# Kernel tuning notes

Hardware: AMD Instinct MI355X
Metric: run time of the kernel (lower is better)

The kernel has to match this reference:

```python
import math
import jax, jax.numpy as jnp
from jax import lax
import numpy as np

D_MODEL = 2048
BATCH = 4
SEQ = 4096
DEPTH = 4

MIX_WIDTH = D_MODEL // 2
N_BRANCH = 4
Q_BLOCK = 128
DA_QK_DIM = 64
DA_V_DIM = 2 * DA_QK_DIM
DA_HEADS = MIX_WIDTH // DA_V_DIM
HG_DK = 128
HG_DV = 128
HG_HEADS = MIX_WIDTH // HG_DK
HG_CHUNK = 64
RW_HEAD = 64
RW_HEADS = MIX_WIDTH // RW_HEAD
RW_W_RANK = 64
RW_A_RANK = 64
RW_V_RANK = 32
RW_LN_EPS = 64e-5
SB_DIM = 128
SB_HEADS = MIX_WIDTH // SB_DIM
REL_BUCKETS = 32
REL_MAX_DIST = 128
LN_EPS = 1e-5
RMS_EPS = 1e-6
DEEPNORM_ALPHA = (2 * DEPTH) ** 0.25
DEEPNORM_BETA = (8 * DEPTH) ** -0.25

RW_MIX = 3 * MIX_WIDTH + RW_W_RANK + RW_A_RANK
COL_SIZES = (
    DA_HEADS * 2 * DA_QK_DIM, DA_HEADS * 2 * DA_QK_DIM, DA_HEADS * DA_V_DIM, MIX_WIDTH,
    HG_HEADS * HG_DK, HG_HEADS * HG_DK, HG_HEADS * HG_DV, MIX_WIDTH,
    RW_MIX, MIX_WIDTH,
    SB_HEADS * SB_DIM, SB_HEADS * SB_DIM, SB_HEADS * SB_DIM, MIX_WIDTH,
    N_BRANCH * D_MODEL,
)
IN_COLS = sum(COL_SIZES)
SPLIT_POINTS = tuple(int(c) for c in np.cumsum(COL_SIZES)[:-1])
RW_SPLITS = (MIX_WIDTH, 2 * MIX_WIDTH, 3 * MIX_WIDTH, 3 * MIX_WIDTH + RW_W_RANK)
MERGE_SPLITS = tuple(D_MODEL * i for i in range(1, N_BRANCH))


def layer_norm(x, g, b, eps=LN_EPS):
    xf = x.astype(jnp.float32)
    mu = jnp.mean(xf, -1, keepdims=True)
    var = jnp.mean(jnp.square(xf - mu), -1, keepdims=True)
    return ((xf - mu) * lax.rsqrt(var + eps) * g + b).astype(x.dtype)


def rms_norm(x, g, eps=RMS_EPS):
    xf = x.astype(jnp.float32)
    return (xf * lax.rsqrt(jnp.mean(xf * xf, -1, keepdims=True) + eps) * g).astype(x.dtype)


def token_shift(z):
    return jnp.pad(z[:, :-1], ((0, 0), (1, 0), (0, 0)))


def t5_bucket(dist):
    max_exact = REL_BUCKETS // 2
    n = jnp.maximum(dist, 0)
    nf = jnp.maximum(n, 1).astype(jnp.float32)
    large = max_exact + (jnp.log(nf / max_exact) / math.log(REL_MAX_DIST / max_exact)
                         * (REL_BUCKETS - max_exact)).astype(jnp.int32)
    large = jnp.minimum(large, REL_BUCKETS - 1)
    return jnp.where(n < max_exact, n, large)


def diff_attention(q, k, v, rel_table, lam, subln_g, layer):
    B, S, H, _, Dk = q.shape
    Dv = v.shape[-1]
    lam_init = 0.8 - 0.6 * math.exp(-0.3 * layer)
    lamf = lam.astype(jnp.float32)
    lam_full = jnp.exp(jnp.sum(lamf[0] * lamf[1])) - jnp.exp(jnp.sum(lamf[2] * lamf[3])) + lam_init
    nb = S // Q_BLOCK
    qb = q.reshape(B, nb, Q_BLOCK, H, 2, Dk).transpose(1, 0, 2, 3, 4, 5)
    kpos = jnp.arange(S)
    scale = Dk ** -0.5

    def block(args):
        qi, bi = args
        qpos = bi * Q_BLOCK + jnp.arange(Q_BLOCK)
        dist = qpos[:, None] - kpos[None, :]
        bias = rel_table[t5_bucket(dist)].astype(jnp.float32).transpose(2, 0, 1)
        s = jnp.einsum('bqhmd,bkhmd->bhmqk', qi, k).astype(jnp.float32) * scale + bias[None, :, None]
        s = jnp.where((dist >= 0)[None, None, None], s, -jnp.inf)
        p = jax.nn.softmax(s, axis=-1)
        a = p[:, :, 0] - lam_full * p[:, :, 1]
        return jnp.einsum('bhqk,bkhd->bqhd', a.astype(v.dtype), v)

    o = lax.map(block, (qb, jnp.arange(nb)))
    o = o.transpose(1, 0, 2, 3, 4).reshape(B, S, H, Dv)
    o = rms_norm(o, subln_g) * (1.0 - lam_init)
    return o.reshape(B, S, H * Dv)


def hgrn2_chunked(q, log_f, k, i):
    B, S, H, Dk = q.shape
    Dv = i.shape[-1]
    nc = S // HG_CHUNK
    f32 = jnp.float32

    def to_chunks(t):
        return t.astype(f32).reshape(B, nc, HG_CHUNK, H, t.shape[-1]).transpose(1, 0, 3, 2, 4)

    causal = jnp.tril(jnp.ones((HG_CHUNK, HG_CHUNK), dtype=bool))[:, :, None]

    def step(state, xs):
        qc, lfc, kc, ic = xs
        b = jnp.cumsum(lfc, axis=2)
        inter = jnp.einsum('bhcd,bhde->bhce', qc * jnp.exp(b), state)
        diff = b[:, :, :, None, :] - b[:, :, None, :, :]
        decay = jnp.exp(jnp.where(causal, diff, -jnp.inf))
        scores = jnp.sum(qc[:, :, :, None, :] * decay * kc[:, :, None, :, :], axis=-1)
        intra = jnp.einsum('bhts,bhse->bhte', scores, ic)
        b_last = b[:, :, -1:, :]
        state = (jnp.exp(b_last[:, :, 0, :])[..., None] * state
                 + jnp.einsum('bhsd,bhse->bhde', kc * jnp.exp(b_last - b), ic))
        return state, inter + intra

    state0 = jnp.zeros((B, H, Dk, Dv), f32)
    _, o = lax.scan(step, state0, (to_chunks(q), to_chunks(log_f), to_chunks(k), to_chunks(i)))
    return o.transpose(1, 0, 3, 2, 4).reshape(B, S, H, Dv)


def rwkv7_scan(r, w, k, v, a, b):
    B, S, H, N = r.shape

    def step(state, xs):
        rt, wt, kt, vt, at, bt = xs
        sa = jnp.einsum('bhvk,bhk->bhv', state, at)
        state = state * wt[:, :, None, :] + sa[..., None] * bt[:, :, None, :] + vt[..., None] * kt[:, :, None, :]
        return state, jnp.einsum('bhvk,bhk->bhv', state, rt)

    xs = tuple(t.transpose(1, 0, 2, 3) for t in (r, w, k, v, a, b))
    _, o = lax.scan(step, jnp.zeros((B, H, N, N), jnp.float32), xs)
    return o.transpose(1, 0, 2, 3)


def rwkv7_branch(zm, zg, v_gate_logit, v_first, mu, w0, w2, a0, a2, k_k, k_a, r_k, lnx_g, lnx_b):
    B, S, _ = zm.shape
    dt = zm.dtype
    f32 = jnp.float32
    zm = (zm + (token_shift(zm) - zm) * mu).astype(f32)
    r, k, v, wd, ad = jnp.split(zm, RW_SPLITS, axis=-1)
    w_log = -jax.nn.softplus(-(w0 + jnp.tanh(wd) @ w2)) - 0.5
    decay = jnp.exp(-jnp.exp(w_log))
    a = jax.nn.sigmoid(a0 + ad @ a2)
    if v_first is None:
        v_first = v
    else:
        v = v + (v_first - v) * jax.nn.sigmoid(v_gate_logit.astype(f32))

    def hd(t):
        return t.reshape(B, S, RW_HEADS, RW_HEAD)

    kk = hd(k * k_k)
    kk = kk / jnp.maximum(jnp.sqrt(jnp.sum(kk * kk, -1, keepdims=True)), 1e-12)
    k = k * (1.0 + (a - 1.0) * k_a)
    rh, kh, vh, ah = hd(r), hd(k), hd(v), hd(a)
    o = rwkv7_scan(rh, hd(decay), kh, vh, -kk, kk * ah)
    mu_o = jnp.mean(o, -1, keepdims=True)
    var_o = jnp.mean(jnp.square(o - mu_o), -1, keepdims=True)
    g_h = lnx_g.reshape(RW_HEADS, RW_HEAD)
    b_h = lnx_b.reshape(RW_HEADS, RW_HEAD)
    o = (o - mu_o) * lax.rsqrt(var_o + RW_LN_EPS) * g_h + b_h
    o = o + jnp.sum(rh * kh * r_k, -1, keepdims=True) * vh
    y = o.reshape(B, S, MIX_WIDTH).astype(dt) * jax.nn.silu(zg)
    return y, v_first


def stick_breaking_attention(q, k, v):
    B, S, H, D = q.shape
    nb = S // Q_BLOCK
    qb = q.reshape(B, nb, Q_BLOCK, H, D).transpose(1, 0, 2, 3, 4)
    kpos = jnp.arange(S)
    scale = D ** -0.5

    def block(args):
        qi, bi = args
        qpos = bi * Q_BLOCK + jnp.arange(Q_BLOCK)
        strict = (qpos[:, None] > kpos[None, :])[None, None]
        z = jnp.einsum('bqhd,bkhd->bhqk', qi, k).astype(jnp.float32) * scale
        log_beta = jax.nn.log_sigmoid(z)
        log_keep = jnp.where(strict, jax.nn.log_sigmoid(-z), 0.0)
        between = lax.cumsum(log_keep, axis=3, reverse=True) - log_keep
        wgt = jnp.where(strict, jnp.exp(log_beta + between), 0.0)
        return jnp.einsum('bhqk,bkhd->bqhd', wgt.astype(v.dtype), v)

    o = lax.map(block, (qb, jnp.arange(nb)))
    return o.transpose(1, 0, 2, 3, 4).reshape(B, S, H * D)


def setup_inputs(seed: int = 0) -> dict:
    key = jax.random.key(seed)
    ks = jax.random.split(key, 32)
    nrm = jax.random.normal
    f32 = jnp.float32
    L1 = DEPTH - 1
    return {
        'x': nrm(ks[0], (BATCH, SEQ, D_MODEL), f32),
        'w_in': nrm(ks[1], (DEPTH, D_MODEL, IN_COLS), f32) * D_MODEL ** -0.5,
        'rel_bias': nrm(ks[2], (REL_BUCKETS, DA_HEADS), f32) * 0.5,
        'da_lambda': nrm(ks[3], (DEPTH, 4, DA_QK_DIM), f32) * 0.1,
        'da_subln': 1.0 + 0.02 * nrm(ks[4], (DEPTH, DA_V_DIM), f32),
        'hg_lower': nrm(ks[5], (DEPTH, HG_HEADS * HG_DK), f32) * 0.5,
        'hg_norm': 1.0 + 0.02 * nrm(ks[6], (DEPTH, HG_DV), f32),
        'rw_mu': jax.random.uniform(ks[7], (DEPTH, RW_MIX), f32),
        'rw_w0': jax.random.uniform(ks[8], (DEPTH, MIX_WIDTH), f32, -6.0, -1.0),
        'rw_w2': nrm(ks[9], (DEPTH, RW_W_RANK, MIX_WIDTH), f32) * 0.1 * RW_W_RANK ** -0.5,
        'rw_a0': nrm(ks[10], (DEPTH, MIX_WIDTH), f32) * 0.1,
        'rw_a2': nrm(ks[11], (DEPTH, RW_A_RANK, MIX_WIDTH), f32) * 0.5 * RW_A_RANK ** -0.5,
        'rw_v1': nrm(ks[12], (L1, D_MODEL, RW_V_RANK), f32) * D_MODEL ** -0.5,
        'rw_v_mu': jax.random.uniform(ks[13], (L1, RW_V_RANK), f32),
        'rw_v0': 1.0 + 0.1 * nrm(ks[14], (L1, MIX_WIDTH), f32),
        'rw_v2': nrm(ks[15], (L1, RW_V_RANK, MIX_WIDTH), f32) * 0.5 * RW_V_RANK ** -0.5,
        'rw_kk': 0.85 + 0.05 * nrm(ks[16], (DEPTH, MIX_WIDTH), f32),
        'rw_ka': 1.0 + 0.05 * nrm(ks[17], (DEPTH, MIX_WIDTH), f32),
        'rw_rk': nrm(ks[18], (DEPTH, RW_HEADS, RW_HEAD), f32) * 0.1,
        'rw_lnx_g': 1.0 + 0.02 * nrm(ks[19], (DEPTH, MIX_WIDTH), f32),
        'rw_lnx_b': 0.02 * nrm(ks[20], (DEPTH, MIX_WIDTH), f32),
        'w_branch': nrm(ks[21], (DEPTH, N_BRANCH, MIX_WIDTH, D_MODEL), f32) * MIX_WIDTH ** -0.5,
        'w_out': nrm(ks[22], (DEPTH, D_MODEL, D_MODEL), f32) * D_MODEL ** -0.5 * DEEPNORM_BETA,
        'ln_g': 1.0 + 0.02 * nrm(ks[23], (DEPTH, D_MODEL), f32),
        'ln_b': 0.02 * nrm(ks[24], (DEPTH, D_MODEL), f32),
    }


def reference(x, w_in, rel_bias, da_lambda, da_subln, hg_lower, hg_norm, rw_mu, rw_w0, rw_w2, rw_a0,
              rw_a2, rw_v1, rw_v_mu, rw_v0, rw_v2, rw_kk, rw_ka, rw_rk, rw_lnx_g, rw_lnx_b,
              w_branch, w_out, ln_g, ln_b):
    B, S, _ = x.shape
    f32 = jnp.float32
    lbs = jnp.cumsum(jax.nn.softmax(hg_lower.astype(f32), axis=0), axis=0)
    lbs = lbs - lbs[0:1]
    h = x
    v_first = None
    for l in range(DEPTH):
        z = h @ w_in[l]
        (a_q, a_k, a_v, a_g, h_q, h_f, h_i, h_g, r_mix, r_g,
         s_q, s_k, s_v, s_g, m_g) = jnp.split(z, SPLIT_POINTS, axis=-1)

        y_a = diff_attention(a_q.reshape(B, S, DA_HEADS, 2, DA_QK_DIM), a_k.reshape(B, S, DA_HEADS, 2, DA_QK_DIM),
                             a_v.reshape(B, S, DA_HEADS, DA_V_DIM), rel_bias, da_lambda[l], da_subln[l], l)
        y_a = y_a * jax.nn.silu(a_g)

        lb = lbs[l]
        zf = h_f.astype(f32)
# ... rest of the reference not shown
```

## Files before the change

kernel.hip:

```cpp
#ifdef EMU
#include "emu.h"
#else
#include <hip/hip_runtime.h>
#include <cstdio>
#include <cstdint>
#endif

#ifndef CFG_D_MODEL
#define CFG_D_MODEL 2048
#endif
#ifndef CFG_BATCH
#define CFG_BATCH 4
#endif
#ifndef CFG_SEQ
#define CFG_SEQ 4096
#endif
#ifndef CFG_DEPTH
#define CFG_DEPTH 4
#endif
constexpr int D = CFG_D_MODEL, NB = CFG_BATCH, S = CFG_SEQ, L = CFG_DEPTH, MIX = D / 2, M = NB * S;
constexpr int AH = MIX / 128, HH = MIX / 128, RH = MIX / 64, SH = MIX / 128;
constexpr int RW_MIX = 3 * MIX + 128;
constexpr int C_AQ = 0, C_AK = MIX, C_AV = 2 * MIX, C_AG = 3 * MIX, C_HQ = 4 * MIX, C_HF = 5 * MIX, C_HI = 6 * MIX, C_HG = 7 * MIX;
constexpr int C_RM = 8 * MIX, C_RG = C_RM + RW_MIX, C_SQ = C_RG + MIX, C_SK = C_SQ + MIX, C_SV = C_SK + MIX, C_SG = C_SV + MIX, C_MG = C_SG + MIX;
// ... 524 lines not shown
        for (int i = 0; i < 16; ++i) o[db][i] = 0.f;
    float mrun = -INFINITY, lrun = 0.f;
    const int nkt = (q0 + 128) / 64;
    KVRegs rg; load_kv(rg, Z, rowb, C_AK + h * 128, C_AV + h * 128, tid);
    store_kv(rg, lds, tid);
    if (nkt > 1) load_kv(rg, Z, rowb + 64, C_AK + h * 128, C_AV + h * 128, tid);
    __syncthreads();
    for (int kt = 0; kt < nkt; ++kt) {
        const int k0 = kt * 64; const lptr buf = lds + (kt & 1) * ATT_BUF;
        if (kt + 1 < nkt) store_kv(rg, lds + ((kt + 1) & 1) * ATT_BUF, tid);
        if (kt + 2 < nkt) load_kv(rg, Z, rowb + k0 + 128, C_AK + h * 128, C_AV + h * 128, tid);
        if (k0 <= qw0 + 31) {
            const bool two = (k0 + 32 <= qw0 + 31);
            const bool far = (qw0 - (k0 + 63) >= 128);
            const float cinit = far ? BT[128] : 0.f;
            f32x16 sc0, sc1;
#pragma unroll
            for (int i = 0; i < 16; ++i) { sc0[i] = cinit; sc1[i] = cinit; }
            { bf16x8 kf0[4], kf1[4];
#pragma unroll
              for (int ds = 0; ds < 4; ++ds) { kf0[ds] = *(const LAS bf16x8*)(buf + ATT_K_OFF + r * ATT_KSTR + mp * 128 + ds * 32 + hh * 16); kf1[ds] = *(const LAS bf16x8*)(buf + ATT_K_OFF + (32 + r) * ATT_KSTR + mp * 128 + ds * 32 + hh * 16); }
              SCHED_FENCE();
#pragma unroll
              for (int ds = 0; ds < 4; ++ds) { sc0 = MFMA32(kf0[ds], qf[ds], sc0); if (two) sc1 = MFMA32(kf1[ds], qf[ds], sc1); } }
            if (!far) {
#pragma unroll
                for (int i = 0; i < 16; ++i) { const int d0 = q - (k0 + crow(i, hh)), d1 = d0 - 32; const int i0 = d0 < 0 ? 0 : (d0 > 128 ? 128 : d0), i1 = d1 < 0 ? 0 : (d1 > 128 ? 128 : d1);
                    sc0[i] = (d0 < 0) ? -INFINITY : sc0[i] + BT[i0]; sc1[i] = (d1 < 0 || !two) ? -INFINITY : sc1[i] + BT[i1]; }
            }
            float mx = fmaxf(sc0[0], sc1[0]);
#pragma unroll
            for (int i = 1; i < 16; ++i) mx = fmaxf(mx, fmaxf(sc0[i], sc1[i]));
            mx = fmaxf(mx, __shfl_xor(mx, 32));
            const float mnew = fmaxf(mrun, mx), alpha = ex2(mrun - mnew);
            float sum = 0.f;
#pragma unroll
            for (int i = 0; i < 16; ++i) { const float e0 = ex2(sc0[i] - mnew), e1 = ex2(sc1[i] - mnew); sc0[i] = e0; sc1[i] = e1; sum += e0 + e1; }
            sum += __shfl_xor(sum, 32);
            lrun = lrun * alpha + sum; mrun = mnew;
            if (ANY(alpha != 1.f)) {
#pragma unroll
                for (int db = 0; db < 4; ++db)
#pragma unroll
                    for (int i = 0; i < 16; ++i) o[db][i] *= alpha; }
            pv_acc(o, sc0, buf, 0, lane); if (two) pv_acc(o, sc1, buf, 1, lane);
        }
        __syncthreads();
    }
    __syncthreads();
    const float inv = 1.f / lrun;
    LAS float* X = (LAS float*)(lds + ATT_X_OFF) + (qs * 32 + r) * 132;
    if (mp == 1) {
#pragma unroll
        for (int db = 0; db < 4; ++db)
#pragma unroll
            for (int g = 0; g < 4; ++g) { f32x4 v; v[0] = o[db][4 * g] * inv * lam_full; v[1] = o[db][4 * g + 1] * inv * lam_full; v[2] = o[db][4 * g + 2] * inv * lam_full; v[3] = o[db][4 * g + 3] * inv * lam_full;
                *(LAS f32x4*)(X + 32 * db + 8 * g + 4 * hh) = v; }
    }
    __syncthreads();
    if (mp == 0) {
        float ss = 0.f;
#pragma unroll
        for (int db = 0; db < 4; ++db)
#pragma unroll
            for (int g = 0; g < 4; ++g) { const f32x4 x1 = *(const LAS f32x4*)(X + 32 * db + 8 * g + 4 * hh);
#pragma unroll
                for (int e = 0; e < 4; ++e) { const float x = o[db][4 * g + e] * inv - x1[e]; o[db][4 * g + e] = x; ss += x * x; } }
        ss += __shfl_xor(ss, 32);
        const float rinv = frsq(ss * (1.f / 128.f) + RMS_EPS) * (1.f - lam_init);
        const float* sg = p->in[I_SUBLN] + (size_t)layer * 128;
        const bf16_t* gp = Z + (rowb + q) * ZLD + C_AG + h * 128; bf16_t* yp = (bf16_t*)(p->ws + WS_Y) + (rowb + q) * (4 * MIX) + 0 * MIX + h * 128;
#pragma unroll
        for (int db = 0; db < 4; ++db)
#pragma unroll
            for (int g = 0; g < 4; ++g) { const int d = 32 * db + 8 * g + 4 * hh; const u32x2 gw = *(const u32x2*)(gp + d); const f32x4 sv = *(const f32x4*)(sg + d);
                u32x2 w; w.x = pk2(o[db][4 * g] * rinv * sv[0] * fsilu(bflo(gw.x)), o[db][4 * g + 1] * rinv * sv[1] * fsilu(bfhi(gw.x)));
                w.y = pk2(o[db][4 * g + 2] * rinv * sv[2] * fsilu(bflo(gw.y)), o[db][4 * g + 3] * rinv * sv[3] * fsilu(bfhi(gw.y)));
// ... 89 lines not shown
    const int g = lane >> 4, i16 = lane & 15, qq = i16 >> 2, pp = i16 & 3;
    const lptr a = img + (dbase + 4 * g + qq) * HG_STR + (col0 + 4 * pp) * 2;
    return cat4(TR_READ(a), TR_READ(a + 16 * HG_STR));
}
constexpr int HG_NC = S / 64, HG_NCH = NB * HH * HG_NC;
DI void phase_hg_local(KP p, int layer, lptr lds, int unit) {
    const int tid = TID(), lane = tid & 63, wid = RFL(tid >> 6), g = lane >> 4, c16 = lane & 15;
    const int c = unit % HG_NC, bh = unit / HG_NC, h = bh % HH, b = bh / HH;
    const bf16_t* Z = (const bf16_t*)(p->ws + WS_Z); const size_t row0 = (size_t)b * S + (size_t)c * 64;
    const float* LBp = (const float*)(p->ws + SM_LB);
    LAS float* EBD = (LAS float*)(lds + HG_VEC); LAS float* QTOT = EBD + 128;
    const int ch = tid & 127, tq = tid >> 7;
    const float lb = LBp[(size_t)layer * MIX + h * 128 + ch], loglb = LBp[(size_t)(L + layer) * MIX + h * 128 + ch], log1m = LBp[(size_t)(2 * L + layer) * MIX + h * 128 + ch];
    __syncthreads();
    constexpr int HG_ST = 73728, HG_STR2 = 784;
#pragma unroll
    for (int i = 0; i < 6; ++i) { const int pc = tid + 512 * i, row = pc / 48, c = pc % 48;
        *(LAS u32x4*)(lds + HG_ST + row * HG_STR2 + c * 16) = *(const u32x4*)(Z + (row0 + row) * ZLD + C_HQ + (c >> 4) * MIX + h * 128 + (c & 15) * 8); }
    __syncthreads();
    float bl[16], qv[16], kv[16], iv[16];
    { const lptr zp = lds + HG_ST + (16 * tq) * HG_STR2 + ch * 2; float run = 0.f;
#pragma unroll
      for (int t = 0; t < 16; ++t) { const float zq = bf2f(*(const LAS bf16_t*)(zp + t * HG_STR2)), zf = bf2f(*(const LAS bf16_t*)(zp + t * HG_STR2 + 256)); iv[t] = bf2f(*(const LAS bf16_t*)(zp + t * HG_STR2 + 512));
          const float ls = -fsoftplus(-zf);
          float lf; if (lb > 0.f) { const float a_ = loglb, b_ = log1m + ls, mx = fmaxf(a_, b_); lf = mx + flog(fexp(a_ - mx) + fexp(b_ - mx)); } else lf = ls;
          run += lf; bl[t] = run; qv[t] = zq; kv[t] = (1.f - lb) * fexp(ls - zf); }
      QTOT[tq * 128 + ch] = run; }
    __syncthreads();
    { const float t0 = QTOT[ch], t1 = QTOT[128 + ch], t2 = QTOT[256 + ch], t3 = QTOT[384 + ch];
      const float pre = (tq > 0 ? t0 : 0.f) + (tq > 1 ? t1 : 0.f) + (tq > 2 ? t2 : 0.f), bref = t0 + t1, blast = bref + t2 + t3;
      unsigned qw[8], kw[8], iw[8];
#pragma unroll
      for (int t = 0; t < 16; t += 2) { const float b0 = pre + bl[t] - bref, b1 = pre + bl[t + 1] - bref;
          qw[t >> 1] = pk2(qv[t] * fexp(b0), qv[t + 1] * fexp(b1)); kw[t >> 1] = pk2(kv[t] * fexp(-b0), kv[t + 1] * fexp(-b1)); iw[t >> 1] = pk2(iv[t], iv[t + 1]); }
      LAS u32x4* dq = (LAS u32x4*)(lds + HG_QT + ch * HG_STR + tq * 32); dq[0] = (u32x4){qw[0], qw[1], qw[2], qw[3]}; dq[1] = (u32x4){qw[4], qw[5], qw[6], qw[7]};
      LAS u32x4* dk = (LAS u32x4*)(lds + HG_KT + ch * HG_STR + tq * 32); dk[0] = (u32x4){kw[0], kw[1], kw[2], kw[3]}; dk[1] = (u32x4){kw[4], kw[5], kw[6], kw[7]};
      LAS u32x4* di = (LAS u32x4*)(lds + HG_IT + ch * HG_STR + tq * 32); di[0] = (u32x4){iw[0], iw[1], iw[2], iw[3]}; di[1] = (u32x4){iw[4], iw[5], iw[6], iw[7]};
      if (tq == 0) { float* VE = (float*)(p->ws + WS_HGVE) + (size_t)unit * 256; VE[ch] = fexp(bref); VE[128 + ch] = fexp(blast); EBD[ch] = fexp(blast - bref); } }
    __syncthreads();
#pragma unroll
    for (int k2 = 0; k2 < 2; ++k2) { const int ti = 2 * wid + k2, tb = ti >> 2, sb = ti & 3;
        f32x4 acc = (f32x4){0.f, 0.f, 0.f, 0.f};
        if (sb <= tb) {
#pragma unroll
            for (int dp = 0; dp < 4; ++dp) acc = MFMA16(hg_trfrag(lds + HG_QT, 16 * tb, 32 * dp, lane), hg_trfrag(lds + HG_KT, 16 * sb, 32 * dp, lane), acc); }
        const int s = 16 * sb + c16;
#pragma unroll
        for (int e = 0; e < 4; ++e) { const int t = 16 * tb + 4 * g + e; *(LAS bf16_t*)(lds + HG_SC + t * HG_STR + s * 2) = f2bf((s <= t) ? acc[e] : 0.f); }
        ((bf16x8*)(p->ws + WS_HGQF))[((size_t)unit * 16 + ti) * 64 + lane] = hg_trfrag(lds + HG_QT, 16 * (ti >> 2), 32 * (ti & 3), lane); }
    __syncthreads();
    bf16x8 ib[2];
#pragma unroll
    for (int ks = 0; ks < 2; ++ks) ib[ks] = *(const LAS bf16x8*)(lds + HG_IT + (16 * wid + c16) * HG_STR + (8 * g + 32 * ks) * 2);
    f32x4* IN = (f32x4*)(p->ws + WS_HGIN) + ((size_t)unit * 8 + wid) * 4 * 64;
#pragma unroll
    for (int tb = 0; tb < 4; ++tb) { f32x4 acc = (f32x4){0.f, 0.f, 0.f, 0.f};
#pragma unroll
        for (int ks = 0; ks < 2; ++ks) acc = MFMA16(*(const LAS bf16x8*)(lds + HG_SC + (16 * tb + c16) * HG_STR + (8 * g + 32 * ks) * 2), ib[ks], acc);
        IN[tb * 64 + lane] = acc; }
    f32x4* DS = (f32x4*)(p->ws + WS_HGDS) + ((size_t)unit * 8 + wid) * 8 * 64;
#pragma unroll
    for (int db = 0; db < 8; ++db) { f32x4 tmp = (f32x4){0.f, 0.f, 0.f, 0.f};
#pragma unroll
        for (int ks = 0; ks < 2; ++ks) tmp = MFMA16(*(const LAS bf16x8*)(lds + HG_KT + (16 * db + c16) * HG_STR + (8 * g + 32 * ks) * 2), ib[ks], tmp);
        const f32x4 ed = *(const LAS f32x4*)(EBD + 16 * db + 4 * g);
        DS[db * 64 + lane] = tmp * ed; }
}
DI void phase_hg_scan(KP p, int unit) {
    const int tid = TID(), lane = tid & 63, wid = RFL(tid >> 6), g = lane >> 4;
    f32x4 st[8];
#pragma unroll
// ... 64 lines not shown
    const int j = item % RC_NSUB, bh = item / RC_NSUB, hd = bh % RH, b = bh / RH, g = lane >> 4, c16 = lane & 15;
    const int t0 = 16 * j; const size_t m0 = (size_t)b * S + t0;
    unsigned char* rec = p->ws + WS_RC + (size_t)item * RC_BYTES;
    const bf16_t* Z = (const bf16_t*)(p->ws + WS_Z); const float* mu = p->in[I_MU] + (size_t)layer * RW_MIX;
    bf16x8 xw[2], xa[2], xv; xv = (bf16x8){0, 0, 0, 0, 0, 0, 0, 0};
    { const bf16_t* cur = Z + (m0 + c16) * ZLD; const bool hp = (t0 + c16) > 0; const bf16_t* prv = hp ? cur - ZLD : cur;
#pragma unroll
      for (int ks = 0; ks < 2; ++ks) { const int jj = 32 * ks + 8 * g;
          const u32x4 cw = *(const u32x4*)(cur + C_RM + 3 * MIX + jj), ca = *(const u32x4*)(cur + C_RM + 3 * MIX + 64 + jj); u32x4 pw = (u32x4){0u, 0u, 0u, 0u}, pa = pw;
          if (hp) { pw = *(const u32x4*)(prv + C_RM + 3 * MIX + jj); pa = *(const u32x4*)(prv + C_RM + 3 * MIX + 64 + jj); }
          const f32x4 m0v = *(const f32x4*)(mu + 3 * MIX + jj), m1v = *(const f32x4*)(mu + 3 * MIX + jj + 4), n0v = *(const f32x4*)(mu + 3 * MIX + 64 + jj), n1v = *(const f32x4*)(mu + 3 * MIX + 64 + jj + 4);
#define LRP(c, q, m) ((c) + ((q) - (c)) * (m))
          xw[ks] = pack8(ftanh(LRP(bflo(cw.x), bflo(pw.x), m0v[0])), ftanh(LRP(bfhi(cw.x), bfhi(pw.x), m0v[1])), ftanh(LRP(bflo(cw.y), bflo(pw.y), m0v[2])), ftanh(LRP(bfhi(cw.y), bfhi(pw.y), m0v[3])),
                         ftanh(LRP(bflo(cw.z), bflo(pw.z), m1v[0])), ftanh(LRP(bfhi(cw.z), bfhi(pw.z), m1v[1])), ftanh(LRP(bflo(cw.w), bflo(pw.w), m1v[2])), ftanh(LRP(bfhi(cw.w), bfhi(pw.w), m1v[3])));
          xa[ks] = pack8(LRP(bflo(ca.x), bflo(pa.x), n0v[0]), LRP(bfhi(ca.x), bfhi(pa.x), n0v[1]), LRP(bflo(ca.y), bflo(pa.y), n0v[2]), LRP(bfhi(ca.y), bfhi(pa.y), n0v[3]),
                         LRP(bflo(ca.z), bflo(pa.z), n1v[0]), LRP(bfhi(ca.z), bfhi(pa.z), n1v[1]), LRP(bflo(ca.w), bflo(pa.w), n1v[2]), LRP(bfhi(ca.w), bfhi(pa.w), n1v[3])); }
      if (layer > 0) { const float* vmu = p->in[I_VMU] + (size_t)(layer - 1) * 32 + 8 * g; const u32x4 cv = *(const u32x4*)(cur + C_VD + 8 * g); u32x4 pv = (u32x4){0u, 0u, 0u, 0u}; if (hp) pv = *(const u32x4*)(prv + C_VD + 8 * g);
          const f32x4 m0v = *(const f32x4*)vmu, m1v = *(const f32x4*)(vmu + 4);
          xv = pack8(LRP(bflo(cv.x), bflo(pv.x), m0v[0]), LRP(bfhi(cv.x), bfhi(pv.x), m0v[1]), LRP(bflo(cv.y), bflo(pv.y), m0v[2]), LRP(bfhi(cv.y), bfhi(pv.y), m0v[3]),
                     LRP(bflo(cv.z), bflo(pv.z), m1v[0]), LRP(bfhi(cv.z), bfhi(pv.z), m1v[1]), LRP(bflo(cv.w), bflo(pv.w), m1v[2]), LRP(bfhi(cv.w), bfhi(pv.w), m1v[3])); }
#undef LRP
    }
    const bf16_t* W2T = (const bf16_t*)(p->ws + SM_W2T) + (size_t)layer * MIX * 64; const bf16_t* A2T = (const bf16_t*)(p->ws + SM_A2T) + (size_t)layer * MIX * 64;
    const bf16_t* V2T = (const bf16_t*)(p->ws + SM_V2T) + (size_t)layer * MIX * 32;
    const bf16_t* zg = Z + (m0 + 4 * g) * ZLD + C_RM + hd * 64 + c16; const bool hpg = (t0 + 4 * g) > 0;
    float ssq[4] = {0.f, 0.f, 0.f, 0.f};
#pragma unroll
    for (int cb = 0; cb < 4; ++cb) { const int ch = hd * 64 + 16 * cb + c16; const float mk = mu[MIX + ch], kk0 = p->in[I_KK][(size_t)layer * MIX + ch]; float pk = hpg ? gbf(zg - ZLD + MIX + 16 * cb) : 0.f;
#pragma unroll
        for (int e = 0; e < 4; ++e) { const float ck = gbf(zg + (size_t)e * ZLD + MIX + 16 * cb), kk = (ck + (pk - ck) * mk) * kk0; ssq[e] += kk * kk; pk = ck; } }
#pragma unroll
    for (int e = 0; e < 4; ++e) { float s = ssq[e]; s += __shfl_xor(s, 1); s += __shfl_xor(s, 2); s += __shfl_xor(s, 4); s += __shfl_xor(s, 8); ssq[e] = 1.f / fmaxf(sqrtf(s), 1e-12f); }
    float bon[4] = {0.f, 0.f, 0.f, 0.f};
#pragma unroll 2
    for (int cb = 0; cb < 4; ++cb) { const int chl = 16 * cb + c16, ch = hd * 64 + chl; const f32x4 z4 = (f32x4){0.f, 0.f, 0.f, 0.f};
        f32x4 lw = z4, la = z4, lv = z4;
#pragma unroll
        for (int ks = 0; ks < 2; ++ks) { lw = MFMA16(xw[ks], *(const bf16x8*)(W2T + (size_t)ch * 64 + 32 * ks + 8 * g), lw); la = MFMA16(xa[ks], *(const bf16x8*)(A2T + (size_t)ch * 64 + 32 * ks + 8 * g), la); }
        if (layer > 0) lv = MFMA16(xv, *(const bf16x8*)(V2T + (size_t)ch * 32 + 8 * g), lv);
        const float mr = mu[ch], mk = mu[MIX + ch], mv = mu[2 * MIX + ch];
        const float w0 = p->in[I_W0][(size_t)layer * MIX + ch], a0 = p->in[I_A0][(size_t)layer * MIX + ch], kk0 = p->in[I_KK][(size_t)layer * MIX + ch], ka = p->in[I_KA][(size_t)layer * MIX + ch];
        const float rk = p->in[I_RK][(size_t)layer * MIX + ch], v0 = p->in[I_V0][(size_t)(layer > 0 ? layer - 1 : 0) * MIX + ch];
        const bf16_t* zc = zg + 16 * cb;
        float pr = 0.f, pk = 0.f, pv = 0.f; if (hpg) { pr = gbf(zc - ZLD); pk = gbf(zc - ZLD + MIX); pv = gbf(zc - ZLD + 2 * MIX); }
        float rr[4], lg[4], k2[4], vv[4], kn[4], aa[4];
#pragma unroll
        for (int e = 0; e < 4; ++e) { const int tl = 4 * g + e, tq = t0 + tl; const float cr = gbf(zc + (size_t)e * ZLD), ck = gbf(zc + (size_t)e * ZLD + MIX), cv = gbf(zc + (size_t)e * ZLD + 2 * MIX);
            rr[e] = cr + (pr - cr) * mr; const float k = ck + (pk - ck) * mk; float v = cv + (pv - cv) * mv; pr = cr; pk = ck; pv = cv;
            const float wlog = -fsoftplus(-(w0 + lw[e])) - 0.5f; aa[e] = fsigmoid(a0 + la[e]);
            float* VF = (float*)(p->ws + WS_VF) + (m0 + tl) * MIX + ch;
            if (layer == 0) { if (tq >= FX_T) *VF = v; } else { const float vf = *VF; v = v + (vf - v) * fsigmoid(v0 + lv[e]); }
            if (tq >= FX_T) ((float*)(p->ws + WS_VV))[(m0 + tl) * MIX + ch] = v;
            kn[e] = k * kk0 * ssq[e]; k2[e] = k * (1.f + (aa[e] - 1.f) * ka); vv[e] = v; lg[e] = -fexp(wlog);
            bon[e] += rr[e] * k2[e] * rk; }
        float pre[4]; pre[0] = lg[0]; pre[1] = pre[0] + lg[1]; pre[2] = pre[1] + lg[2]; pre[3] = pre[2] + lg[3];
        const float G0 = __shfl(pre[3], c16), G1 = __shfl(pre[3], 16 + c16), G2 = __shfl(pre[3], 32 + c16), G3 = __shfl(pre[3], 48 + c16);
        const float P = (g > 0 ? G0 : 0.f) + (g > 1 ? G1 : 0.f) + (g > 2 ? G2 : 0.f), tot = (G0 + G1) + (G2 + G3), gC = fexp(tot);
        if (g == 0) ((float*)(rec + RC_GAM))[chl] = gC;
        float av[4], bv[4], kv[4];
        float gprev = fexp(P);
#pragma unroll
        for (int e = 0; e < 4; ++e) { const float lwt = P + pre[e], gt = fexp(lwt), gp = gprev, gi = frcp(gt); gprev = gt; const int t = 4 * g + e;
            av[e] = -kn[e] * gp; bv[e] = kn[e] * aa[e] * gi; kv[e] = k2[e] * gi;
            *(LAS bf16_t*)(wl + t * 128 + chl * 2) = f2bf(av[e]); *(LAS bf16_t*)(wl + 2048 + t * 128 + chl * 2) = f2bf(rr[e] * gt);
            *(LAS bf16_t*)(wl + 4096 + t * 128 + chl * 2) = f2bf(bv[e]); *(LAS bf16_t*)(wl + 6144 + t * 128 + chl * 2) = f2bf(kv[e]); }
        *(LAS u32x2*)(wl + 8192 + chl * 32 + 8 * g) = (u32x2){pk2(av[0], av[1]), pk2(av[2], av[3])}; *(LAS u32x2*)(wl + 10240 + chl * 32 + 8 * g) = (u32x2){pk2(vv[0], vv[1]), pk2(vv[2], vv[3])};
        *(LAS u32x2*)(wl + 12288 + chl * 32 + 8 * g) = (u32x2){pk2(bv[0] * gC, bv[1] * gC), pk2(bv[2] * gC, bv[3] * gC)}; *(LAS u32x2*)(wl + 14336 + chl * 32 + 8 * g) = (u32x2){pk2(kv[0] * gC, kv[1] * gC), pk2(kv[2] * gC, kv[3] * gC)}; }
// ... 219 lines not shown
        ((float*)(p->ws + WS_VV))[m * MIX + ch] = v;
        if (lane == 0) ((float*)(p->ws + WS_BON))[m * RH + hd] = bon;
        { const float an = -kk, bn = kk * a; float sa = 0.f, ov = 0.f;
          const int nt = (t == 0) ? 0 : 2 * t - 1;
#pragma unroll
          for (int i = 0; i < 2 * FX_T - 1; ++i) if (i < nt) { sa += xs[i] * wave_sum64(ys[i] * an); ys[i] *= decay; ov += xs[i] * wave_sum64(ys[i] * r); }
          if (t > 0) { ov += sa * wave_sum64(bn * r); }
          ov += v * wave_sum64(k2 * r);
#pragma unroll
          for (int i = 0; i < 2 * FX_T - 1; ++i) { if (t > 0 && i == nt) { xs[i] = sa; ys[i] = bn; } if (i == ((t == 0) ? 0 : nt + 1)) { xs[i] = v; ys[i] = k2; } }
          ((float*)(p->ws + WS_OEXC))[((size_t)b * FX_T + t) * MIX + ch] = ov; } }
}
DI void fx_hgrn(KP p, int layer, int item, int lane) {
    const int h = item % HH, b = item / HH;
    const float* ZF = (const float*)(p->ws + WS_ZF) + (size_t)b * FX_T * ZLD; const float* LBp = (const float*)(p->ws + SM_LB);
    float q[FX_T][2], kx[FX_T][2], Bc[FX_T][2], iv[FX_T][2];
#pragma unroll
    for (int u = 0; u < 2; ++u) { const int d = h * 128 + lane + 64 * u; const float lb = LBp[(size_t)layer * MIX + d]; float run = 0.f;
#pragma unroll
        for (int t = 0; t < FX_T; ++t) { const float* z = ZF + (size_t)t * ZLD; const float zf = z[C_HF + d]; q[t][u] = z[C_HQ + d]; iv[t][u] = z[C_HI + d];
            const float sg = 1.f / (1.f + expf(-zf)); run += logf(lb + (1.f - lb) * sg); Bc[t][u] = run; kx[t][u] = (1.f - lb) * (1.f - sg); } }
    float* OEX = (float*)(p->ws + WS_OEX) + (size_t)item * FX_T * 128;
#pragma unroll
    for (int t = 0; t < FX_T; ++t) { float o0 = 0.f, o1 = 0.f;
#pragma unroll
        for (int s = 0; s <= t; ++s) { const float c = wave_sum64(q[t][0] * kx[s][0] * expf(Bc[t][0] - Bc[s][0]) + q[t][1] * kx[s][1] * expf(Bc[t][1] - Bc[s][1])); o0 += c * iv[s][0]; o1 += c * iv[s][1]; }
        OEX[t * 128 + lane] = o0; OEX[t * 128 + 64 + lane] = o1; }
}
DI void phase_fx_fix(KP p, int layer) {
    const int tid = TID(), lane = tid & 63, gw = blockIdx.x * 8 + (tid >> 6), NGW = gridDim.x * 8;
    for (int it = gw; it < NB * RH + NB * HH; it += NGW) { if (it < NB * RH) fx_rwkv(p, layer, it, lane); else fx_hgrn(p, layer, it - NB * RH, lane); }
}
constexpr int NWAVES = 8, LDS_RING = 131072, MISC_OFF = LDS_RING + 320, LDS_BYTES = 147456;
constexpr int CW_BAR = 4096, CW_WQ = 16384;
enum { PH_INPROJ = 0, PH_RWPREP, PH_RWLOC, PH_MIX, PH_RWPOST, PH_BRANCH, PH_SUM, PH_OUT, PH_LN, PH_COUNT };
constexpr int U_SCAN = NB * RH, U_HG = NB * HH, U_HGC = NB * HH * (S / 64), U_AA = NB * AH * (S / 128), U_AD = NB * SH * (S / 256), U_MIX = U_SCAN + U_HG + U_AA + U_AD;

struct Args { Params p; int do_pro, l_lo, l_hi, ph_lo, ph_hi, mega, pad0, pad1; };

#ifndef EMU
#define XB_TMO      128
#define XB_XCNT(j)  (256  + 64 * (j))
#define XB_XSUB(j)  (1280 + 64 * (j))
#define XB_XGEN(j)  (2304 + 64 * (j))
#define XB_TOP      3328
#define XB_TOPGEN   3392
#define XCD_BAR_WORDS 3456
#define XB_SPIN_CAP (1u << 18)
__device__ __forceinline__ unsigned xb_ld(unsigned* p)              { return __hip_atomic_load(p, __ATOMIC_RELAXED, __HIP_MEMORY_SCOPE_AGENT); }
__device__ __forceinline__ unsigned xb_add(unsigned* p, unsigned v) { return __hip_atomic_fetch_add(p, v, __ATOMIC_RELAXED, __HIP_MEMORY_SCOPE_AGENT); }
__device__ __forceinline__ unsigned xb_xcc_id() { return (unsigned)__builtin_amdgcn_s_getreg((3 << 11) | 20) & 0xFu; }
#define XB_SPIN(cond, bar) do { unsigned _sp = 0; while (cond) { __builtin_amdgcn_s_sleep(1); \
    if ((++_sp & 255u) == 0u) { if (xb_ld(&(bar)[XB_TMO])) break; if (_sp > XB_SPIN_CAP) { atomicAdd(&(bar)[XB_TMO], 1u); break; } } } } while (0)
struct XcdBarrier { unsigned* bar; unsigned x; volatile LAS unsigned* st; };
__device__ __forceinline__ XcdBarrier xcd_barrier_post(unsigned* bar, volatile LAS unsigned* st) {
    XcdBarrier b; b.bar = bar; b.x = xb_xcc_id(); b.st = st;
    if (threadIdx.x == 0) (void)xb_add(&bar[XB_XCNT(b.x)], 1u);
    return b;
}
__device__ __forceinline__ void xcd_barrier_complete(unsigned* bar, unsigned x, unsigned& nloc, unsigned& nx) {
    const unsigned G = gridDim.x * gridDim.y * gridDim.z;
    unsigned sum, cnt, mine, sp = 0u;
    for (;;) {
        sum = 0u; cnt = 0u; mine = 0u;
#pragma unroll
        for (unsigned j = 0; j < 16; ++j) { const unsigned c = xb_ld(&bar[XB_XCNT(j)]); sum += c; cnt += (c > 0u) ? 1u : 0u; mine = (j == x) ? c : mine; }
        if (sum == G) break;
// ... 48 lines not shown
#define DBG_PHMASK 0xffff
#endif
struct BranchOrder {
    pg8::StaticOrder so;
    DM bool next(int i, pg8::Unit& u) const { if (!so.next(i, u)) return false; u.ka = (u.pn / (D / 256)) * MIX; return true; }
    DM void a_ready(const pg8::Unit&) const {}
    DM void done(const pg8::Unit&) const {}
};
#ifndef PROBE_REP
#define PROBE_REP 0
#endif
#ifndef PROBE_PREPSEL
#define PROBE_PREPSEL 7
#endif
#ifndef PROBE_MIXREP
#define PROBE_MIXREP 15
#endif
#ifndef DBG_MIXMASK
#define DBG_MIXMASK 15
#endif
DI void run_phase(KP p, int rep, int l, int ph, lptr lds) {
    unsigned char* ws = p->ws;
    if (!((DBG_PHMASK >> ph) & 1)) return;
    if (ph == PH_INPROJ) {
        pg8::Gemm g{(const bf16_t*)(ws + WS_XN), (const bf16_t*)(ws + WS_WIN) + (size_t)l * NP * D, M, NP, D, D, D};
        EpiInproj E{(bf16_t*)(ws + WS_Z), ZLD, (bf16_t*)(ws + WS_RHO), CG0 / 256};
#ifndef EMU
        pg8::StaticOrder so; so.init(M, NP, gridDim.x, blockIdx.x);
        pg8::gemm_phase<EpiInproj, pg8::StaticOrder, true, true, D, D, D>((LAS unsigned char*)lds, g, so, E);
#endif
        { const int first = (M / 256) * (NP / 256) % (int)gridDim.x;
          for (int s = ((int)blockIdx.x - first + (int)gridDim.x) % (int)gridDim.x; s < FX_NSTRIP; s += gridDim.x) phase_fx_project(p, l, lds, s); }
    } else if (ph == PH_RWPREP) {
        const int psel = rep ? PROBE_PREPSEL : 7;
        if (psel & 1) phase_rw_local(p, l, lds);
        if (psel & 2) phase_fx_fix(p, l);
        if (psel & 4) for (int u = blockIdx.x; u < U_HGC; u += gridDim.x) phase_hg_local(p, l, lds, u);
    } else if (ph == PH_RWLOC) {
    } else if (ph == PH_MIX) {
        unsigned* head = (unsigned*)(ws + WS_CTL) + CW_WQ + 64 * l + (rep ? 32 * 64 : 0);
        for (;;) { int u = next_unit(head, lds); if (u >= U_MIX) break;
            const int mm = rep ? PROBE_MIXREP : DBG_MIXMASK;
            if (u < U_SCAN) { if (mm & 1) phase_rw_scan(p, lds, u); continue; } u -= U_SCAN;
            if (u < U_HG) { if (mm & 2) phase_hg_scan(p, u); continue; } u -= U_HG;
            if (u < U_AA) { if (mm & 4) phase_att_a(p, l, lds, u); continue; } u -= U_AA;
            if (mm & 8) phase_att_d(p, l, lds, u); }
    } else if (ph == PH_RWPOST) {
        phase_rw_post(p, l);
        for (int u = blockIdx.x; u < U_HGC; u += gridDim.x) phase_hg_out(p, l, lds, u);
    } else if (ph == PH_BRANCH) {
        pg8::Gemm g{(const bf16_t*)(ws + WS_Y), (const bf16_t*)(ws + WS_WBR) + (size_t)l * D * 4 * MIX, M, D, 4 * MIX, 4 * MIX, 4 * MIX};
        EpiMerged E{(bf16_t*)(ws + WS_MG), D, (const bf16_t*)(ws + WS_RHO)};
#ifndef EMU
        pg8::StaticOrder so; so.init(M, D, gridDim.x, blockIdx.x);
        pg8::gemm_phase<EpiMerged, pg8::StaticOrder, true, true, 4 * MIX, 4 * MIX, 4 * MIX>((LAS unsigned char*)lds, g, so, E);
#endif
    } else if (ph == PH_SUM) {
    } else if (ph == PH_OUT) {
        pg8::Gemm g{(const bf16_t*)(ws + WS_MG), (const bf16_t*)(ws + WS_WOUT) + (size_t)l * D * D, M, D, D, D, D};
        EpiF32 E{(float*)(ws + WS_OUTF), D};
#ifndef EMU
        pg8::StaticOrder so; so.init(M, D, gridDim.x, blockIdx.x);
        pg8::gemm_phase<EpiF32, pg8::StaticOrder, true, true, D, D, D>((LAS unsigned char*)lds, g, so, E);
#endif
    } else if (ph == PH_LN) {
        phase_ln(p, l);
    }
}

#ifndef EMU
__global__ void __launch_bounds__(NWAVES * 64, 2) fwd(Args a) {
    extern __shared__ __attribute__((aligned(16))) unsigned char lds_raw[];
    lptr lds = (lptr)lds_raw;
    volatile LAS unsigned* MISC = (volatile LAS unsigned*)(lds + MISC_OFF);
    for (int u = threadIdx.x; u < (LDS_BYTES - LDS_RING) / 4; u += NWAVES * 64) ((LAS unsigned*)(lds + LDS_RING))[u] = 0u;
    __syncthreads();
    typedef const __attribute__((address_space(4))) Args* KA;
    KA ka = (KA)__builtin_amdgcn_kernarg_segment_ptr();
    const int mega = ka->mega, do_pro = ka->do_pro, l_lo = ka->l_lo, l_hi = ka->l_hi, ph_lo = ka->ph_lo, ph_hi = ka->ph_hi;
    auto kp = [&]() -> KP { KA k2 = ka; asm volatile("" : "+s"(k2)); return &k2->p; };
    XcdBarrier bar; bar.bar = (unsigned*)(ka->p.ws + WS_CTL) + CW_BAR; bar.x = 0; bar.st = nullptr;
    if (mega) bar = xcd_barrier_post((unsigned*)(ka->p.ws + WS_CTL) + CW_BAR, MISC + 8);
#define SEAM() do { if (mega) xcd_barrier(bar); } while (0)
    if (do_pro != 0 && ((DBG_PHMASK >> 8) & 1) != 0) { phase_prologue(kp(), lds); SEAM(); }
    for (int l = l_lo; l < l_hi; ++l) {
        if (ph_lo <= PH_INPROJ && PH_INPROJ < ph_hi) { run_phase(kp(), 0, l, PH_INPROJ, lds); SEAM(); if ((PROBE_REP >> PH_INPROJ) & 1) { run_phase(kp(), 1, l, PH_INPROJ, lds); SEAM(); } }
        if (ph_lo <= PH_RWPREP && PH_RWPREP < ph_hi) { run_phase(kp(), 0, l, PH_RWPREP, lds); SEAM(); if ((PROBE_REP >> PH_RWPREP) & 1) { run_phase(kp(), 1, l, PH_RWPREP, lds); SEAM(); } }
        if (ph_lo <= PH_MIX && PH_MIX < ph_hi) { run_phase(kp(), 0, l, PH_MIX, lds); SEAM(); if ((PROBE_REP >> PH_MIX) & 1) { run_phase(kp(), 1, l, PH_MIX, lds); SEAM(); } }
        if (ph_lo <= PH_RWPOST && PH_RWPOST < ph_hi) { run_phase(kp(), 0, l, PH_RWPOST, lds); SEAM(); if ((PROBE_REP >> PH_RWPOST) & 1) { run_phase(kp(), 1, l, PH_RWPOST, lds); SEAM(); } }
        if (ph_lo <= PH_BRANCH && PH_BRANCH < ph_hi) { run_phase(kp(), 0, l, PH_BRANCH, lds); SEAM(); if ((PROBE_REP >> PH_BRANCH) & 1) { run_phase(kp(), 1, l, PH_BRANCH, lds); SEAM(); } }
        if (ph_lo <= PH_OUT && PH_OUT < ph_hi) { run_phase(kp(), 0, l, PH_OUT, lds); SEAM(); if ((PROBE_REP >> PH_OUT) & 1) { run_phase(kp(), 1, l, PH_OUT, lds); SEAM(); } }
        if (ph_lo <= PH_LN && PH_LN < ph_hi) { run_phase(kp(), 0, l, PH_LN, lds); SEAM(); }
    }
#undef SEAM
}

#ifndef MK_MEGA
#define MK_MEGA 1
#endif
extern "C" void kernel_launch(void* const* d_in, const int* in_sizes, int n_in, void* d_out, int out_size, void* d_ws, size_t ws_size, hipStream_t stream) {
    static int grid = 0;
    if (grid == 0) {
        if (n_in != 25 || in_sizes[0] != M * D || out_size != M * D || ws_size < WS_END) { fprintf(stderr, "kernel_launch: shape/workspace mismatch (n_in %d, in0 %d, out %d, ws %zu need %zu)\n", n_in, n_in > 0 ? in_sizes[0] : -1, out_size, ws_size, (size_t)WS_END); grid = -1; return; }
        int dev = 0, cus = 0, per_cu = 0;
        if (hipGetDevice(&dev) != hipSuccess || hipDeviceGetAttribute(&cus, hipDeviceAttributeMultiprocessorCount, dev) != hipSuccess) { grid = -1; return; }
        if (hipFuncSetAttribute((const void*)fwd, hipFuncAttributeMaxDynamicSharedMemorySize, LDS_BYTES) != hipSuccess) { fprintf(stderr, "kernel_launch: hipFuncSetAttribute failed\n"); grid = -1; return; }
        if (hipOccupancyMaxActiveBlocksPerMultiprocessor(&per_cu, (const void*)fwd, NWAVES * 64, LDS_BYTES) != hipSuccess || per_cu < 1) fprintf(stderr, "kernel_launch: occupancy query says %d\n", per_cu);
        (void)hipGetLastError();
        grid = cus;
    }
    if (grid < 0) return;
    (void)hipMemsetAsync((char*)d_ws + WS_CTL, 0, CTL_BYTES, stream);
    Args a{};
    for (int i = 0; i < 25; ++i) a.p.in[i] = (const float*)d_in[i];
    a.p.out = (float*)d_out; a.p.ws = (unsigned char*)d_ws;
    if (MK_MEGA) {
        a.do_pro = 1; a.l_lo = 0; a.l_hi = L; a.ph_lo = 0; a.ph_hi = PH_COUNT; a.mega = 1;
        hipLaunchKernelGGL(fwd, dim3(grid), dim3(NWAVES * 64), LDS_BYTES, stream, a);
    } else {
        a.mega = 0; a.do_pro = 1; a.l_lo = 0; a.l_hi = 0; a.ph_lo = 0; a.ph_hi = 0;
// ... 8 lines not shown
```

Before: 12.67 ms.

## Merge RWKV prep into mix phase with arrival counter; lazy softmax rescale

The separate RWKV/HGRN local-prep phase and its grid-wide barrier are removed and the prep is folded into the start of the mix phase. Scan work units spin on an arrival counter until every block has finished prep, while attention units start right away. The attention softmax now rescales only when the running max grows by more than a threshold, and HGRN decay exponents are clamped to avoid overflow. A loop unroll pragma is also widened. The spin wait has a timeout that could break correctness if it fires, and the lazy rescale lets exponentials grow up to 2^6.

Measured after the change: 12.52 ms. No clear change (-1.2%).

```diff
diff --git a/kernel.hip b/kernel.hip
--- a/kernel.hip
+++ b/kernel.hip
@@ -580,17 +580,16 @@
 #pragma unroll
             for (int i = 1; i < 16; ++i) mx = fmaxf(mx, fmaxf(sc0[i], sc1[i]));
             mx = fmaxf(mx, __shfl_xor(mx, 32));
-            const float mnew = fmaxf(mrun, mx), alpha = ex2(mrun - mnew);
+            if (ANY(mx > mrun + 6.f)) { const float mnew = fmaxf(mrun, mx), alpha = ex2(mrun - mnew); lrun *= alpha; mrun = mnew;
+#pragma unroll
+                for (int db = 0; db < 4; ++db)
+#pragma unroll
+                    for (int i = 0; i < 16; ++i) o[db][i] *= alpha; }
             float sum = 0.f;
 #pragma unroll
-            for (int i = 0; i < 16; ++i) { const float e0 = ex2(sc0[i] - mnew), e1 = ex2(sc1[i] - mnew); sc0[i] = e0; sc1[i] = e1; sum += e0 + e1; }
+            for (int i = 0; i < 16; ++i) { const float e0 = ex2(sc0[i] - mrun), e1 = ex2(sc1[i] - mrun); sc0[i] = e0; sc1[i] = e1; sum += e0 + e1; }
             sum += __shfl_xor(sum, 32);
-            lrun = lrun * alpha + sum; mrun = mnew;
-            if (ANY(alpha != 1.f)) {
-#pragma unroll
-                for (int db = 0; db < 4; ++db)
-#pragma unroll
-                    for (int i = 0; i < 16; ++i) o[db][i] *= alpha; }
+            lrun += sum;
             pv_acc(o, sc0, buf, 0, lane); if (two) pv_acc(o, sc1, buf, 1, lane);
         }
         __syncthreads();
@@ -746,11 +745,12 @@
       unsigned qw[8], kw[8], iw[8];
 #pragma unroll
       for (int t = 0; t < 16; t += 2) { const float b0 = pre + bl[t] - bref, b1 = pre + bl[t + 1] - bref;
-          qw[t >> 1] = pk2(qv[t] * fexp(b0), qv[t + 1] * fexp(b1)); kw[t >> 1] = pk2(kv[t] * fexp(-b0), kv[t + 1] * fexp(-b1)); iw[t >> 1] = pk2(iv[t], iv[t + 1]); }
+          const float c0 = fminf(fmaxf(b0, -80.f), 80.f), c1 = fminf(fmaxf(b1, -80.f), 80.f);
+          qw[t >> 1] = pk2(qv[t] * fexp(c0), qv[t + 1] * fexp(c1)); kw[t >> 1] = pk2(kv[t] * fexp(-c0), kv[t + 1] * fexp(-c1)); iw[t >> 1] = pk2(iv[t], iv[t + 1]); }
       LAS u32x4* dq = (LAS u32x4*)(lds + HG_QT + ch * HG_STR + tq * 32); dq[0] = (u32x4){qw[0], qw[1], qw[2], qw[3]}; dq[1] = (u32x4){qw[4], qw[5], qw[6], qw[7]};
       LAS u32x4* dk = (LAS u32x4*)(lds + HG_KT + ch * HG_STR + tq * 32); dk[0] = (u32x4){kw[0], kw[1], kw[2], kw[3]}; dk[1] = (u32x4){kw[4], kw[5], kw[6], kw[7]};
       LAS u32x4* di = (LAS u32x4*)(lds + HG_IT + ch * HG_STR + tq * 32); di[0] = (u32x4){iw[0], iw[1], iw[2], iw[3]}; di[1] = (u32x4){iw[4], iw[5], iw[6], iw[7]};
-      if (tq == 0) { float* VE = (float*)(p->ws + WS_HGVE) + (size_t)unit * 256; VE[ch] = fexp(bref); VE[128 + ch] = fexp(blast); EBD[ch] = fexp(blast - bref); } }
+      if (tq == 0) { float* VE = (float*)(p->ws + WS_HGVE) + (size_t)unit * 256; VE[ch] = fexp(fmaxf(bref, -80.f)); VE[128 + ch] = fexp(blast); EBD[ch] = fexp(fmaxf(blast - bref, -80.f)); } }
     __syncthreads();
 #pragma unroll
     for (int k2 = 0; k2 < 2; ++k2) { const int ti = 2 * wid + k2, tb = ti >> 2, sb = ti & 3;
@@ -881,7 +881,7 @@
 #pragma unroll
     for (int e = 0; e < 4; ++e) { float s = ssq[e]; s += __shfl_xor(s, 1); s += __shfl_xor(s, 2); s += __shfl_xor(s, 4); s += __shfl_xor(s, 8); ssq[e] = 1.f / fmaxf(sqrtf(s), 1e-12f); }
     float bon[4] = {0.f, 0.f, 0.f, 0.f};
-#pragma unroll 2
+#pragma unroll
     for (int cb = 0; cb < 4; ++cb) { const int chl = 16 * cb + c16, ch = hd * 64 + chl; const f32x4 z4 = (f32x4){0.f, 0.f, 0.f, 0.f};
         f32x4 lw = z4, la = z4, lv = z4;
 #pragma unroll
@@ -1167,7 +1167,7 @@
     for (int it = gw; it < NB * RH + NB * HH; it += NGW) { if (it < NB * RH) fx_rwkv(p, layer, it, lane); else fx_hgrn(p, layer, it - NB * RH, lane); }
 }
 constexpr int NWAVES = 8, LDS_RING = 131072, MISC_OFF = LDS_RING + 320, LDS_BYTES = 147456;
-constexpr int CW_BAR = 4096, CW_WQ = 16384;
+constexpr int CW_BAR = 4096, CW_WQ = 16384, CW_ARR = 32768;
 enum { PH_INPROJ = 0, PH_RWPREP, PH_RWLOC, PH_MIX, PH_RWPOST, PH_BRANCH, PH_SUM, PH_OUT, PH_LN, PH_COUNT };
 constexpr int U_SCAN = NB * RH, U_HG = NB * HH, U_HGC = NB * HH * (S / 64), U_AA = NB * AH * (S / 128), U_AD = NB * SH * (S / 256), U_MIX = U_SCAN + U_HG + U_AA + U_AD;
 
@@ -1282,17 +1282,38 @@
         { const int first = (M / 256) * (NP / 256) % (int)gridDim.x;
           for (int s = ((int)blockIdx.x - first + (int)gridDim.x) % (int)gridDim.x; s < FX_NSTRIP; s += gridDim.x) phase_fx_project(p, l, lds, s); }
     } else if (ph == PH_RWPREP) {
+    } else if (ph == PH_RWLOC) {
+    } else if (ph == PH_MIX) {
         const int psel = rep ? PROBE_PREPSEL : 7;
         if (psel & 1) phase_rw_local(p, l, lds);
         if (psel & 2) phase_fx_fix(p, l);
         if (psel & 4) for (int u = blockIdx.x; u < U_HGC; u += gridDim.x) phase_hg_local(p, l, lds, u);
-    } else if (ph == PH_RWLOC) {
-    } else if (ph == PH_MIX) {
+        unsigned* arrive = (unsigned*)(ws + WS_CTL) + CW_ARR + 64 * l + (rep ? 32 * 64 : 0);
+#ifndef EMU
+        asm volatile("s_waitcnt vmcnt(0)" ::: "memory");
+#endif
+        __syncthreads();
+#ifdef EMU
+        if (threadIdx.x == 0) *arrive += 1;
+#else
+        if (threadIdx.x == 0) { __builtin_amdgcn_fence(__ATOMIC_RELEASE, "agent"); __hip_atomic_fetch_add(arrive, 1u, __ATOMIC_RELAXED, __HIP_MEMORY_SCOPE_AGENT); }
+#endif
         unsigned* head = (unsigned*)(ws + WS_CTL) + CW_WQ + 64 * l + (rep ? 32 * 64 : 0);
         for (;;) { int u = next_unit(head, lds); if (u >= U_MIX) break;
             const int mm = rep ? PROBE_MIXREP : DBG_MIXMASK;
-            if (u < U_SCAN) { if (mm & 1) phase_rw_scan(p, lds, u); continue; } u -= U_SCAN;
-            if (u < U_HG) { if (mm & 2) phase_hg_scan(p, u); continue; } u -= U_HG;
+            if (u < U_SCAN + U_HG) {
+                if (threadIdx.x == 0) {
+#ifdef EMU
+                    while (*(volatile unsigned*)arrive < gridDim.x) emu_yield();
+#else
+                    unsigned sp = 0; while (__hip_atomic_load(arrive, __ATOMIC_RELAXED, __HIP_MEMORY_SCOPE_AGENT) < gridDim.x) { __builtin_amdgcn_s_sleep(2); if (++sp > (1u << 22)) break; }
+                    __builtin_amdgcn_fence(__ATOMIC_ACQUIRE, "agent"); asm volatile("s_waitcnt vmcnt(0)" ::: "memory");
+#endif
+                }
+                __syncthreads();
+                if (u < U_SCAN) { if (mm & 1) phase_rw_scan(p, lds, u); } else if (mm & 2) phase_hg_scan(p, u - U_SCAN);
+                continue; }
+            u -= U_SCAN + U_HG;
             if (u < U_AA) { if (mm & 4) phase_att_a(p, l, lds, u); continue; } u -= U_AA;
             if (mm & 8) phase_att_d(p, l, lds, u); }
     } else if (ph == PH_RWPOST) {
@@ -1335,7 +1356,6 @@
     if (do_pro != 0 && ((DBG_PHMASK >> 8) & 1) != 0) { phase_prologue(kp(), lds); SEAM(); }
     for (int l = l_lo; l < l_hi; ++l) {
         if (ph_lo <= PH_INPROJ && PH_INPROJ < ph_hi) { run_phase(kp(), 0, l, PH_INPROJ, lds); SEAM(); if ((PROBE_REP >> PH_INPROJ) & 1) { run_phase(kp(), 1, l, PH_INPROJ, lds); SEAM(); } }
-        if (ph_lo <= PH_RWPREP && PH_RWPREP < ph_hi) { run_phase(kp(), 0, l, PH_RWPREP, lds); SEAM(); if ((PROBE_REP >> PH_RWPREP) & 1) { run_phase(kp(), 1, l, PH_RWPREP, lds); SEAM(); } }
         if (ph_lo <= PH_MIX && PH_MIX < ph_hi) { run_phase(kp(), 0, l, PH_MIX, lds); SEAM(); if ((PROBE_REP >> PH_MIX) & 1) { run_phase(kp(), 1, l, PH_MIX, lds); SEAM(); } }
         if (ph_lo <= PH_RWPOST && PH_RWPOST < ph_hi) { run_phase(kp(), 0, l, PH_RWPOST, lds); SEAM(); if ((PROBE_REP >> PH_RWPOST) & 1) { run_phase(kp(), 1, l, PH_RWPOST, lds); SEAM(); } }
         if (ph_lo <= PH_BRANCH && PH_BRANCH < ph_hi) { run_phase(kp(), 0, l, PH_BRANCH, lds); SEAM(); if ((PROBE_REP >> PH_BRANCH) & 1) { run_phase(kp(), 1, l, PH_BRANCH, lds); SEAM(); } }
```
